# Optimization experiments

Measured on AMD Instinct MI355X. Metric: run time of the kernel, lower is better.

## Reference

```python
"""Hybrid decoder layer (Hymba-style parallel head groups) with DeepNorm post-normalisation.

Per layer:
  proj = x @ w_in                       one combined input projection, columns partitioned as
                                        [pool (1024) | hgrn q (1024) | hgrn f (1024) | hgrn i (1024) | hgrn out-gate (1024)]
  mixer A: causal multi-scale pooling (PoolFormer), 4 channel groups, trailing windows 2/4/8/16
  mixer B: HGRN2 gated linear recurrence with state expansion, 8 heads, dk = dv = 128, chunkwise
  mix  = concat([A, B]) @ w_out         one output projection
  x    = LayerNorm(alpha * x + mix)
  x    = LayerNorm(alpha * x + ConvFFN(x))   gated MLP with causal depthwise conv (width 3)
Input x: (BATCH, SEQ, D_MODEL) float32. Output: (BATCH, SEQ, D_MODEL).
"""
import jax, jax.numpy as jnp
from jax import lax

D_MODEL = 2048
BATCH = 2
SEQ = 4096
DEPTH = 1

POOL_WIDTH = D_MODEL // 2
POOL_WINDOWS = (2, 4, 8, 16)
N_POOL_GROUPS = len(POOL_WINDOWS)
POOL_GROUP_DIM = POOL_WIDTH // N_POOL_GROUPS
HGRN_WIDTH = D_MODEL - POOL_WIDTH
HGRN_DK = 128
HGRN_HEADS = HGRN_WIDTH // HGRN_DK
HGRN_DV = HGRN_WIDTH // HGRN_HEADS
HGRN_KEY_WIDTH = HGRN_HEADS * HGRN_DK
CHUNK = 64
IN_COLS = POOL_WIDTH + 2 * HGRN_KEY_WIDTH + 2 * HGRN_WIDTH
D_FF = 5632
CONV_WIDTH = 3
ALPHA = (2.0 * DEPTH) ** 0.25
BETA = (8.0 * DEPTH) ** -0.25
LN_EPS = 1e-5
RMS_EPS = 1e-6


def layer_norm(x, g, b):
    x32 = x.astype(jnp.float32)
    mu = jnp.mean(x32, axis=-1, keepdims=True)
    var = jnp.mean(jnp.square(x32 - mu), axis=-1, keepdims=True)
    y = (x32 - mu) * lax.rsqrt(var + LN_EPS) * g.astype(jnp.float32) + b.astype(jnp.float32)
    return y.astype(x.dtype)


def pool_mixer(u, pool_w, pool_b, pool_scale):
    """u: (B, S, POOL_WIDTH). Causal trailing-window mean (count excludes padding) minus token,
    then per-group linear map and per-channel scale."""
    B, S, _ = u.shape
    u32 = u.astype(jnp.float32).reshape(B, S, N_POOL_GROUPS, POOL_GROUP_DIM)
    cs = jnp.cumsum(u32, axis=1)
    pos = jnp.arange(S)
    pooled = []
    for gi, w in enumerate(POOL_WINDOWS):
        c = cs[:, :, gi]
        c_prev = jnp.pad(c, ((0, 0), (w, 0), (0, 0)))[:, :S]
        cnt = jnp.minimum(pos + 1, w).astype(jnp.float32)[None, :, None]
        pooled.append((c - c_prev) / cnt)
    pooled = jnp.stack(pooled, axis=2) - u32
    y = jnp.einsum('bsgc,gcd->bsgd', pooled.astype(u.dtype), pool_w) + pool_b
    return y.reshape(B, S, POOL_WIDTH) * pool_scale


def hgrn2_mixer(q, f_logit, v, gate, lb, g_norm):
    """HGRN2: f = lb + (1-lb)*sigmoid(f_logit); S_t = diag(f_t) S_{t-1} + (1-f_t) outer v_t;
    o_t = S_t^T q_t, per-head RMSNorm, output gate silu(gate). Chunkwise scan over CHUNK blocks."""
    B, S, _ = q.shape
    H, dk, dv, C = HGRN_HEADS, HGRN_DK, HGRN_DV, CHUNK
    n_chunks = S // C
    lb32 = lb.astype(jnp.float32)
    f = lb32 + (1.0 - lb32) * jax.nn.sigmoid(f_logit.astype(jnp.float32))
    log_f = jnp.log(f)
    k = 1.0 - f

    def to_chunks(t, d):
        return t.astype(jnp.float32).reshape(B, n_chunks, C, H, d).transpose(1, 0, 3, 2, 4)

    qc, kc, gc, vc = to_chunks(q, dk), to_chunks(k, dk), to_chunks(log_f, dk), to_chunks(v, dv)
    causal = jnp.tril(jnp.ones((C, C), dtype=bool))[:, :, None]

    def step(state, inp):
        qt, kt, gt, vt = inp
        b = jnp.cumsum(gt, axis=-2)
        o_inter = jnp.einsum('bhck,bhkv->bhcv', qt * jnp.exp(b), state)
        diff = b[:, :, :, None, :] - b[:, :, None, :, :]
        decay = jnp.exp(jnp.where(causal, diff, -jnp.inf))
        scores = jnp.einsum('bhtk,bhsk,bhtsk->bhts', qt, kt, decay)
        o_intra = jnp.einsum('bhts,bhsv->bhtv', scores, vt)
        b_last = b[:, :, -1:, :]
        new_state = (jnp.exp(b_last[:, :, 0, :])[..., None] * state
                     + jnp.einsum('bhsk,bhsv->bhkv', kt * jnp.exp(b_last - b), vt))
        return new_state, o_inter + o_intra

    s0 = jnp.zeros((B, H, dk, dv), jnp.float32)
    _, o = lax.scan(step, s0, (qc, kc, gc, vc))
    o = o.transpose(1, 0, 3, 2, 4).reshape(B, S, H, dv)
    o = o * lax.rsqrt(jnp.mean(jnp.square(o), axis=-1, keepdims=True) + RMS_EPS)
    o = o.reshape(B, S, H * dv) * g_norm.astype(jnp.float32)
    o = o * jax.nn.silu(gate.astype(jnp.float32))
    return o.astype(q.dtype)


def conv_ffn(h, w_up, conv_w, conv_b, w_down):
    """Gated MLP with causal depthwise conv (width 3) between up-projection and activation."""
    S = h.shape[1]
    u = h @ w_up
    up = jnp.pad(u, ((0, 0), (CONV_WIDTH - 1, 0), (0, 0)))
    uc = conv_b + sum(conv_w[j] * up[:, j:j + S] for j in range(CONV_WIDTH))
    g, val = jnp.split(uc, 2, axis=-1)
    return (jax.nn.silu(g) * val) @ w_down


def setup_inputs(seed: int = 0) -> dict:
    key = jax.random.key(seed)
    ks = jax.random.split(key, 20)
    L = DEPTH
    nrm = lambda k, shape: jax.random.normal(k, shape, jnp.float32)
    return {
        "x": nrm(ks[0], (BATCH, SEQ, D_MODEL)),
        "w_in": nrm(ks[1], (L, D_MODEL, IN_COLS)) * D_MODEL ** -0.5,
        "pool_w": nrm(ks[2], (L, N_POOL_GROUPS, POOL_GROUP_DIM, POOL_GROUP_DIM)) * POOL_GROUP_DIM ** -0.5,
        "pool_b": 0.02 * nrm(ks[3], (L, N_POOL_GROUPS, POOL_GROUP_DIM)),
        "pool_scale": 1.0 + 0.1 * nrm(ks[4], (L, POOL_WIDTH)),
        "hgrn_lb_logits": 1.0 + 0.5 * nrm(ks[5], (L + 1, HGRN_KEY_WIDTH)),
        "hgrn_g_norm": 1.0 + 0.02 * nrm(ks[6], (L, HGRN_WIDTH)),
        "w_out": nrm(ks[7], (L, D_MODEL, D_MODEL)) * D_MODEL ** -0.5 * BETA,
        "ln1_g": 1.0 + 0.02 * nrm(ks[8], (L, D_MODEL)),
        "ln1_b": 0.02 * nrm(ks[9], (L, D_MODEL)),
        "w_up": nrm(ks[10], (L, D_MODEL, 2 * D_FF)) * D_MODEL ** -0.5,
        "conv_w": nrm(ks[11], (L, CONV_WIDTH, 2 * D_FF)) * CONV_WIDTH ** -0.5,
        "conv_b": 0.02 * nrm(ks[12], (L, 2 * D_FF)),
        "w_down": nrm(ks[13], (L, D_FF, D_MODEL)) * D_FF ** -0.5 * BETA,
        "ln2_g": 1.0 + 0.02 * nrm(ks[14], (L, D_MODEL)),
        "ln2_b": 0.02 * nrm(ks[15], (L, D_MODEL)),
    }


def reference(x, w_in, pool_w, pool_b, pool_scale, hgrn_lb_logits, hgrn_g_norm, w_out,
              ln1_g, ln1_b, w_up, conv_w, conv_b, w_down, ln2_g, ln2_b):
    lb_all = jnp.cumsum(jax.nn.softmax(hgrn_lb_logits.astype(jnp.float32), axis=0), axis=0)
    for l in range(DEPTH):
        proj = x @ w_in[l]
        o1 = POOL_WIDTH
        o2 = o1 + HGRN_KEY_WIDTH
        o3 = o2 + HGRN_KEY_WIDTH
        o4 = o3 + HGRN_WIDTH
        u_pool = proj[..., :o1]
        q, f_logit, v, gate = proj[..., o1:o2], proj[..., o2:o3], proj[..., o3:o4], proj[..., o4:]
        a_out = pool_mixer(u_pool, pool_w[l], pool_b[l], pool_scale[l])
        b_out = hgrn2_mixer(q, f_logit, v, gate, lb_all[l], hgrn_g_norm[l])
        mix = jnp.concatenate([a_out, b_out], axis=-1) @ w_out[l]
        x = layer_norm(ALPHA * x + mix, ln1_g[l], ln1_b[l])
        x = layer_norm(ALPHA * x + conv_ffn(x, w_up[l], conv_w[l], conv_b[l], w_down[l]), ln2_g[l], ln2_b[l])
    return x
```

## Files before the change

### kernel.hip

```cpp
#include <hip/hip_runtime.h>
#include <hip/hip_cooperative_groups.h>
#include <cstdio>
#include <cstdint>
namespace cg = cooperative_groups;
namespace pg8 {
#define PG8_LAS __attribute__((address_space(3)))
typedef unsigned short bf16_t;
typedef short bf16x8 __attribute__((ext_vector_type(8)));
typedef float f32x4 __attribute__((ext_vector_type(4)));
typedef unsigned u32x4 __attribute__((ext_vector_type(4)));
constexpr int BM = 256, BK = 64, HALF = 128, HTB = HALF * BK * 2  , STAGE_BYTES = 8 * HTB, NXCD = 8, WGM = 8;

__host__ __device__ __forceinline__ int lds_byte(int r, int c) { const int st = (r >> 4) * 2 + (c >> 5), rr = r & 15, cc = c & 31, ob = rr * 64 + cc * 2; return st * 1024 + (ob ^ (((ob >> 9) & 1) << 5)); }
__host__ __device__ __forceinline__ void stage_rc(int b, int& R, int& C) { const int st = b / 1024, sb = b % 1024, swz = sb ^ (((sb >> 9) & 1) << 5); R = (st >> 1) * 16 + swz / 64; C = (st & 1) * 32 + (swz % 64) / 2; }
__host__ __device__ __forceinline__ int perm32(int rho) { const int n = rho >> 4, i = rho & 15; return 8 * (i >> 2) + 4 * n + (i & 3); }

struct Unit { int pm, pn; };
struct Gemm { const bf16_t* A; const bf16_t* Bt; int M, N, K, lda, apn; };

struct StaticOrder {
    int nM, nN, nwg, G, c;
    __host__ __device__ void init(int M, int N, int G_, int c_) { nM = M / BM; nN = N / BM; nwg = nM * nN; G = G_; c = c_; }
    __host__ __device__ bool next(int i, Unit& u) const {
        const long L = (long)i * G + c; if (L >= nwg) return false;
        int wgid = (int)L; { const int q = nwg / NXCD, r = nwg % NXCD, xcd = wgid % NXCD, off = wgid / NXCD; wgid = (xcd < r ? xcd * (q + 1) : r * (q + 1) + (xcd - r) * q) + off; }
        const int nig = WGM * nN, gid = wgid / nig, fm = gid * WGM, gsz = (nM - fm) < WGM ? (nM - fm) : WGM;
        u.pm = fm + ((wgid % nig) % gsz); u.pn = (wgid % nig) / gsz; return true;
    }
    __device__ __forceinline__ void a_ready(const Unit&) const {}
    __device__ __forceinline__ void done(const Unit&) const {}
};

__device__ __forceinline__ unsigned cvt_pk_bf16(float lo, float hi) { unsigned r; asm volatile("v_cvt_pk_bf16_f32 %0, %1, %2" : "=v"(r) : "v"(lo), "v"(hi)); return r; }
typedef float f32x2 __attribute__((ext_vector_type(2)));
template <class Epi, class Sched, bool ALIGN_EPI = false, bool SP2 = false>
__device__ __forceinline__ void gemm_phase(PG8_LAS unsigned char* lds, const Gemm g, const Sched& S, const Epi& E) {
    const int tid = threadIdx.x, wid = __builtin_amdgcn_readfirstlane(tid >> 6), lane = tid & 63, wr = wid >> 2, wc = wid & 3, fr = lane & 15, fq = lane >> 4;
    const int K = g.K, nt = K / BK;
    unsigned voffA[2], voffB[2];
#pragma unroll
    for (int i = 0; i < 2; ++i) { int R, C; stage_rc(tid * 16 + i * 8192, R, C); const int Rb = Epi::PERM ? ((R & ~31) + perm32(R & 31)) : R;
        voffA[i] = (unsigned)(R * g.lda + C) * 2u; voffB[i] = (unsigned)(Rb * K + C) * 2u; }
    const size_t kstep = (size_t)(BK * 2);
    const size_t hstepA = (size_t)HALF * g.lda * 2, hstepB = (size_t)HALF * K * 2;
    const size_t tstepA = 2 * hstepA, tstepB = 2 * hstepB, apnb = (size_t)g.apn * 2;
    const unsigned ldsw = (unsigned)wid * 1024u;
    const int aoff = lds_byte(wr * 64 + fr, fq * 8), boff = lds_byte(wc * 32 + fr, fq * 8);
#define PG8_SA(b, h) (((b) * 2 + (h)) * HTB)
#define PG8_SB(b, h) ((4 + (b) * 2 + (h)) * HTB)
#define PG8_STAGE(bufoff, gbase, voff) do { _Pragma("unroll") for (int _i = 0; _i < 2; ++_i) \
        __builtin_amdgcn_global_load_lds((const unsigned*)((const char*)(gbase) + (voff)[_i]), (PG8_LAS unsigned*)(lds + (bufoff) + ldsw + _i * 8192), 16, 0, 0); } while (0)
#define PG8_LDA(dst, b, h) do { _Pragma("unroll") for (int m = 0; m < 4; ++m) _Pragma("unroll") for (int k = 0; k < 2; ++k) dst[m][k] = *(const PG8_LAS bf16x8*)(lds + PG8_SA(b, h) + aoff + m * 2048 + k * 1024); } while (0)
#define PG8_LDB(dst, b, h) do { _Pragma("unroll") for (int n = 0; n < 2; ++n) _Pragma("unroll") for (int k = 0; k < 2; ++k) dst[n][k] = *(const PG8_LAS bf16x8*)(lds + PG8_SB(b, h) + boff + n * 2048 + k * 1024); } while (0)
#define PG8_MMA(ai, bj, At, Bt) do { __builtin_amdgcn_s_setprio(1); _Pragma("unroll") for (int m = 0; m < 4; ++m) _Pragma("unroll") for (int n = 0; n < 2; ++n) _Pragma("unroll") for (int k = 0; k < 2; ++k) \
        acc[ai][bj][m][n] = __builtin_amdgcn_mfma_f32_16x16x32_bf16(Bt[n][k], At[m][k], acc[ai][bj][m][n], 0, 0, 0); __builtin_amdgcn_s_setprio(0); } while (0)
#define PG8_WAIT_V(n) asm volatile("s_waitcnt vmcnt(" #n ")" ::: "memory")
#define PG8_WAIT_L(n) asm volatile("s_waitcnt lgkmcnt(" #n ")" ::: "memory")
#define PG8_BAR __builtin_amdgcn_s_barrier()
#define PG8_SCHED __builtin_amdgcn_sched_barrier(0)
    Unit cur, nxt; int ui = 0;
    if (!S.next(0, cur)) return;
    f32x4 acc[2][2][4][2];
#pragma unroll
    for (int a = 0; a < 2; ++a)
#pragma unroll
        for (int b = 0; b < 2; ++b)
#pragma unroll
            for (int m = 0; m < 4; ++m)
#pragma unroll
                for (int n = 0; n < 2; ++n) acc[a][b][m][n] = (f32x4){0.f, 0.f, 0.f, 0.f};
    bf16x8 At[4][2], B0[2][2], B1[2][2];
    const char* cA = (const char*)g.A + (size_t)cur.pm * tstepA + (size_t)cur.pn * apnb; const char* cB = (const char*)g.Bt + (size_t)cur.pn * tstepB;
    S.a_ready(cur);
    if constexpr (SP2) {
        PG8_STAGE(PG8_SB(0, 0), cB, voffB); PG8_STAGE(PG8_SB(0, 1), cB + hstepB, voffB); PG8_STAGE(PG8_SA(0, 0), cA, voffA); PG8_STAGE(PG8_SA(0, 1), cA + hstepA, voffA);
        if (wr == 1) PG8_BAR;
        PG8_WAIT_V(2); PG8_BAR;
        PG8_STAGE(PG8_SB(1, 0), cB + kstep, voffB); PG8_STAGE(PG8_SA(1, 0), cA + kstep, voffA); PG8_STAGE(PG8_SB(1, 1), cB + hstepB + kstep, voffB);
        PG8_WAIT_V(6); PG8_BAR;
    } else {
        PG8_STAGE(PG8_SB(0, 0), cB, voffB); PG8_STAGE(PG8_SA(0, 0), cA, voffA); PG8_STAGE(PG8_SB(0, 1), cB + hstepB, voffB); PG8_STAGE(PG8_SA(0, 1), cA + hstepA, voffA);
        if (wr == 1) PG8_BAR;
        PG8_WAIT_V(4); PG8_BAR;
        PG8_STAGE(PG8_SB(1, 0), cB + kstep, voffB); PG8_STAGE(PG8_SA(1, 0), cA + kstep, voffA); PG8_STAGE(PG8_SB(1, 1), cB + hstepB + kstep, voffB);
        PG8_WAIT_V(6); PG8_BAR;
    }
    for (;;) {
        const bool has_next = S.next(ui + 1, nxt);
        const char* nA = has_next ? (const char*)g.A + (size_t)nxt.pm * tstepA + (size_t)nxt.pn * apnb : cA; const char* nB = has_next ? (const char*)g.Bt + (size_t)nxt.pn * tstepB : cB;
        for (int t = 0; t < nt; t += 2) {
            const bool last = (t == nt - 2);
            const char* a1 = cA + (size_t)(t + 1) * kstep;
            const char* a2 = last ? nA : cA + (size_t)(t + 2) * kstep; const char* b2 = last ? nB : cB + (size_t)(t + 2) * kstep;
            const char* a3 = a2 + kstep; const char* b3 = b2 + kstep;
            if (last && has_next) S.a_ready(nxt);
            if constexpr (SP2) {
            PG8_LDB(B0, 0, 0); PG8_LDB(B1, 0, 1); PG8_SCHED; PG8_LDA(At, 0, 0); PG8_STAGE(PG8_SA(1, 1), a1 + hstepA, voffA);
            PG8_WAIT_V(8); PG8_WAIT_L(0); PG8_BAR; PG8_MMA(0, 0, At, B0); PG8_MMA(0, 1, At, B1); PG8_BAR; PG8_SCHED;
            PG8_LDA(At, 0, 1); PG8_STAGE(PG8_SB(0, 0), b2, voffB); PG8_STAGE(PG8_SB(0, 1), b2 + hstepB, voffB); PG8_STAGE(PG8_SA(0, 0), a2, voffA);
            PG8_WAIT_V(8); PG8_WAIT_L(0); PG8_BAR; PG8_MMA(1, 0, At, B0); PG8_MMA(1, 1, At, B1); PG8_BAR; PG8_SCHED;
            PG8_LDB(B0, 1, 0); PG8_LDB(B1, 1, 1); PG8_SCHED; PG8_LDA(At, 1, 0); PG8_STAGE(PG8_SA(0, 1), a2 + hstepA, voffA);
            PG8_WAIT_V(8); PG8_WAIT_L(0); PG8_BAR; PG8_MMA(0, 0, At, B0); PG8_MMA(0, 1, At, B1); PG8_BAR; PG8_SCHED;
            PG8_LDA(At, 1, 1); PG8_STAGE(PG8_SB(1, 0), b3, voffB); PG8_STAGE(PG8_SB(1, 1), b3 + hstepB, voffB); PG8_STAGE(PG8_SA(1, 0), a3, voffA);
            PG8_WAIT_V(8); PG8_WAIT_L(0); PG8_BAR; PG8_MMA(1, 0, At, B0); PG8_MMA(1, 1, At, B1); PG8_BAR; PG8_SCHED;
            } else {
            PG8_LDB(B0, 0, 0); PG8_SCHED; PG8_LDA(At, 0, 0); PG8_STAGE(PG8_SA(1, 1), a1 + hstepA, voffA);
            PG8_WAIT_L(8); PG8_BAR; PG8_WAIT_L(0); PG8_MMA(0, 0, At, B0); PG8_BAR; PG8_SCHED;
            PG8_LDB(B1, 0, 1); PG8_STAGE(PG8_SB(0, 0), b2, voffB);
            PG8_BAR; PG8_WAIT_L(0); PG8_MMA(0, 1, At, B1); PG8_BAR;
            PG8_LDA(At, 0, 1); PG8_STAGE(PG8_SA(0, 0), a2, voffA);
            PG8_BAR; PG8_WAIT_L(0); PG8_MMA(1, 0, At, B0); PG8_BAR; PG8_SCHED;
            PG8_STAGE(PG8_SB(0, 1), b2 + hstepB, voffB);
            PG8_WAIT_V(6); PG8_BAR; PG8_MMA(1, 1, At, B1); PG8_BAR;
            PG8_LDB(B0, 1, 0); PG8_SCHED; PG8_LDA(At, 1, 0); PG8_STAGE(PG8_SA(0, 1), a2 + hstepA, voffA);
            PG8_WAIT_L(8); PG8_BAR; PG8_WAIT_L(0); PG8_MMA(0, 0, At, B0); PG8_BAR; PG8_SCHED;
            PG8_LDB(B1, 1, 1); PG8_STAGE(PG8_SB(1, 0), b3, voffB);
            PG8_BAR; PG8_WAIT_L(0); PG8_MMA(0, 1, At, B1); PG8_BAR;
            PG8_LDA(At, 1, 1); PG8_STAGE(PG8_SA(1, 0), a3, voffA);
            PG8_BAR; PG8_WAIT_L(0); PG8_MMA(1, 0, At, B0); PG8_BAR; PG8_SCHED;
            PG8_STAGE(PG8_SB(1, 1), b3 + hstepB, voffB);
            PG8_WAIT_V(6); PG8_BAR; PG8_MMA(1, 1, At, B1); PG8_BAR;
            }
        }
        if constexpr (ALIGN_EPI) { if (wr == 0) PG8_BAR; }
        if constexpr (!Epi::AFTER_DRAIN) { E(acc, cur, wr, wc, fr, fq); S.done(cur); }
        if (!has_next) break;
#pragma unroll
        for (int a = 0; a < 2; ++a)
#pragma unroll
            for (int b = 0; b < 2; ++b)
#pragma unroll
                for (int m = 0; m < 4; ++m)
#pragma unroll
                    for (int n = 0; n < 2; ++n) acc[a][b][m][n] = (f32x4){0.f, 0.f, 0.f, 0.f};
        cur = nxt; cA = nA; cB = nB; ++ui;
        if constexpr (ALIGN_EPI) { if (wr == 1) PG8_BAR; }
    }
    PG8_WAIT_V(0);
    if constexpr (!ALIGN_EPI) { if (wr == 0) PG8_BAR; }
    PG8_BAR;
    if constexpr (Epi::AFTER_DRAIN) { E.fused(acc, cur, wr, wc, fr, fq, lds, wid, lane); S.done(cur); }
#undef PG8_SA
#undef PG8_SB
#undef PG8_STAGE
#undef PG8_LDA
#undef PG8_LDB
#undef PG8_MMA
#undef PG8_WAIT_V
#undef PG8_WAIT_L
#undef PG8_BAR
#undef PG8_SCHED
}
}
namespace pg8 {
__device__ __forceinline__ float sigmoidf_(float x) { return 1.0f / (1.0f + __expf(-x)); }
struct EpiInProj {
    static constexpr bool PERM = true, AFTER_DRAIN = false;
    bf16_t *UP, *Q, *V, *GT; float* G; const float* lbl;
    __device__ __forceinline__ void operator()(const f32x4 (&acc)[2][2][4][2], const Unit& u, int wr, int wc, int fr, int fq) const {
        const int sec = u.pn >> 2, colt = (u.pn & 3) * BM;
        const int row0 = u.pm * BM + wr * 64 + fr, col0 = colt + wc * 32 + 8 * fq;
        if (sec == 2) {
#pragma unroll
            for (int bj = 0; bj < 2; ++bj) {
                float lb[8];
#pragma unroll
                for (int e = 0; e < 8; ++e) { const int c = col0 + bj * HALF + e; lb[e] = 1.0f / (1.0f + __expf(lbl[1024 + c] - lbl[c])); }
#pragma unroll
                for (int ai = 0; ai < 2; ++ai)
#pragma unroll
                    for (int m = 0; m < 4; ++m) {
                        float* rowp = G + (size_t)(row0 + ai * HALF + m * 16) * 1024 + col0 + bj * HALF;
                        f32x4 o0, o1;
#pragma unroll
                        for (int e = 0; e < 4; ++e) {
                            o0[e] = __logf(lb[e] + (1.0f - lb[e]) * sigmoidf_(acc[ai][bj][m][0][e]));
                            o1[e] = __logf(lb[4 + e] + (1.0f - lb[4 + e]) * sigmoidf_(acc[ai][bj][m][1][e]));
                        }
                        *(f32x4*)rowp = o0; *(f32x4*)(rowp + 4) = o1;
                    }
            }
        } else {
            bf16_t* base = sec == 0 ? UP : (sec == 1 ? Q : (sec == 3 ? V : GT));
#pragma unroll
            for (int ai = 0; ai < 2; ++ai)
#pragma unroll
                for (int m = 0; m < 4; ++m) {
                    bf16_t* rowp = base + (size_t)(row0 + ai * HALF + m * 16) * 1024 + col0;
#pragma unroll
                    for (int bj = 0; bj < 2; ++bj) {
                        f32x4 v0 = acc[ai][bj][m][0], v1 = acc[ai][bj][m][1];
                        if (sec == 4) {
#pragma unroll
                            for (int e = 0; e < 4; ++e) { v0[e] = v0[e] * sigmoidf_(v0[e]); v1[e] = v1[e] * sigmoidf_(v1[e]); }
                        }
                        u32x4 w; w.x = cvt_pk_bf16(v0[0], v0[1]); w.y = cvt_pk_bf16(v0[2], v0[3]); w.z = cvt_pk_bf16(v1[0], v1[1]); w.w = cvt_pk_bf16(v1[2], v1[3]);
                        *(u32x4*)(rowp + bj * HALF) = w;
                    }
                }
        }
    }
};
struct EpiBf16 {
    static constexpr bool PERM = true, AFTER_DRAIN = false;
    bf16_t* O; int ldc; const float* bias; const float* scale;
    __device__ __forceinline__ void operator()(const f32x4 (&acc)[2][2][4][2], const Unit& u, int wr, int wc, int fr, int fq) const {
        const int row0 = u.pm * BM + wr * 64 + fr, col0 = u.pn * BM + wc * 32 + 8 * fq;
        f32x4 bv[2][2], sv[2][2];
#pragma unroll
        for (int bj = 0; bj < 2; ++bj)
#pragma unroll
            for (int n = 0; n < 2; ++n) {
                bv[bj][n] = bias ? *(const f32x4*)(bias + col0 + bj * HALF + 4 * n) : (f32x4){0.f, 0.f, 0.f, 0.f};
                sv[bj][n] = scale ? *(const f32x4*)(scale + col0 + bj * HALF + 4 * n) : (f32x4){1.f, 1.f, 1.f, 1.f};
            }
#pragma unroll
        for (int ai = 0; ai < 2; ++ai)
#pragma unroll
            for (int m = 0; m < 4; ++m) {
                bf16_t* rowp = O + (size_t)(row0 + ai * HALF + m * 16) * ldc + col0;
#pragma unroll
                for (int bj = 0; bj < 2; ++bj) {
                    const f32x4 v0 = (acc[ai][bj][m][0] + bv[bj][0]) * sv[bj][0], v1 = (acc[ai][bj][m][1] + bv[bj][1]) * sv[bj][1];
                    u32x4 w; w.x = cvt_pk_bf16(v0[0], v0[1]); w.y = cvt_pk_bf16(v0[2], v0[3]); w.z = cvt_pk_bf16(v1[0], v1[1]); w.w = cvt_pk_bf16(v1[2], v1[3]);
                    *(u32x4*)(rowp + bj * HALF) = w;
                }
            }
    }
};
struct EpiResF32 {
    static constexpr bool PERM = true, AFTER_DRAIN = false;
    const float* base; float* out; int ldc; float alpha;
    __device__ __forceinline__ void operator()(const f32x4 (&acc)[2][2][4][2], const Unit& u, int wr, int wc, int fr, int fq) const {
        const int row0 = u.pm * BM + wr * 64 + fr, col0 = u.pn * BM + wc * 32 + 8 * fq;
#pragma unroll
        for (int ai = 0; ai < 2; ++ai)
#pragma unroll
            for (int m = 0; m < 4; ++m) {
                const size_t off = (size_t)(row0 + ai * HALF + m * 16) * ldc + col0;
#pragma unroll
                for (int bj = 0; bj < 2; ++bj) {
                    const f32x4 b0 = *(const f32x4*)(base + off + bj * HALF), b1 = *(const f32x4*)(base + off + bj * HALF + 4);
                    *(f32x4*)(out + off + bj * HALF) = b0 * alpha + acc[ai][bj][m][0];
                    *(f32x4*)(out + off + bj * HALF + 4) = b1 * alpha + acc[ai][bj][m][1];
                }
            }
    }
};
}
#define LAS __attribute__((address_space(3)))
typedef unsigned short bf16;
typedef float f32x4 __attribute__((ext_vector_type(4)));
typedef float f32x2 __attribute__((ext_vector_type(2)));
typedef unsigned u32x4 __attribute__((ext_vector_type(4)));
typedef unsigned u32x2 __attribute__((ext_vector_type(2)));
typedef short bf16x8 __attribute__((ext_vector_type(8)));
constexpr int NT = 512, NWAVES = 8;
constexpr int SEQ = 4096, M = 8192, DM = 2048, INC = 5120, PW = 1024, HW_ = 1024, FF = 5632, FF2 = 11264, NH = 8, CH = 64, NCH = SEQ / CH;
constexpr int NUNIT = 2 * NH * NCH;
constexpr float ALPHA = 1.189207115002721f, LN_EPS = 1e-5f, RMS_EPS = 1e-6f;
constexpr size_t MiB = 1u << 20;
constexpr size_t WS_WDN = 1 * MiB, WS_WPOOL = 23 * MiB, WS_WIN = 24 * MiB, WS_WOUT = 44 * MiB, WS_WUP = 52 * MiB, WS_X1B = 96 * MiB;
constexpr size_t WS_XB = 128 * MiB  , WS_UP = 160 * MiB, WS_Q = 176 * MiB, WS_G = 192 * MiB, WS_V = 224 * MiB, WS_GT = 240 * MiB, WS_PL = 256 * MiB, WS_S = 272 * MiB, WS_DEC = 336 * MiB;
constexpr size_t WS_U = 128 * MiB  , WS_HH = 24 * MiB  ;
constexpr size_t WS_END = 337 * MiB;
constexpr int LDS_BYTES = 147456;

__device__ __forceinline__ unsigned pk2(float lo, float hi) { return pg8::cvt_pk_bf16(lo, hi); }
__device__ __forceinline__ float bf2f(unsigned short h) { return __uint_as_float((unsigned)h << 16); }
__device__ __forceinline__ float bflo(unsigned w) { return __uint_as_float(w << 16); }
__device__ __forceinline__ float bfhi(unsigned w) { return __uint_as_float(w & 0xffff0000u); }
__device__ __forceinline__ float wave_sum(float v) {
#pragma unroll
    for (int o = 1; o < 64; o <<= 1) v += __shfl_xor(v, o);
    return v;
}
__device__ __forceinline__ float expc(float x) { return __expf(fminf(x, 80.0f)); }

__device__ __forceinline__ void p0_transpose_item(const float* W, int K, int N, bf16* WT, int row_off, LAS float* scr, int item, int lane) {
    const int nblk = N / 32, kb = item / nblk, nb = item % nblk, k0 = 64 * kb, n0 = 32 * nb;
#pragma unroll 8
    for (int i = 0; i < 32; ++i) { const int kk = 2 * i + (lane >> 5); scr[kk * 33 + (lane & 31)] = W[(size_t)(k0 + kk) * N + n0 + (lane & 31)]; }
    asm volatile("s_waitcnt lgkmcnt(0)" ::: "memory");
    const int c = lane & 7;
#pragma unroll
    for (int j = 0; j < 4; ++j) { const int n = (lane >> 3) + 8 * j; const LAS float* s = scr + (8 * c) * 33 + n;
        u32x4 o; o.x = pk2(s[0 * 33], s[1 * 33]); o.y = pk2(s[2 * 33], s[3 * 33]); o.z = pk2(s[4 * 33], s[5 * 33]); o.w = pk2(s[6 * 33], s[7 * 33]);
        *(u32x4*)(WT + (size_t)(row_off + n0 + n) * K + k0 + 8 * c) = o; }
    asm volatile("s_waitcnt lgkmcnt(0)" ::: "memory");
}

__device__ __forceinline__ void ln_rows(const float* Y, float* Xo, bf16* Xb, const float* gam, const float* bet, int gw, int ngw, int lane) {
    for (int r = gw; r < M; r += ngw) {
        const f32x4* yr = (const f32x4*)(Y + (size_t)r * DM) + lane;
        f32x4 v[8]; float s = 0.f;
#pragma unroll
        for (int j = 0; j < 8; ++j) { v[j] = yr[64 * j]; s += (v[j].x + v[j].y) + (v[j].z + v[j].w); }
        const float mean = wave_sum(s) * (1.f / DM); float s2 = 0.f;
#pragma unroll
        for (int j = 0; j < 8; ++j) { v[j] = v[j] - mean; s2 += (v[j].x * v[j].x + v[j].y * v[j].y) + (v[j].z * v[j].z + v[j].w * v[j].w); }
        const float rstd = 1.0f / sqrtf(wave_sum(s2) * (1.f / DM) + LN_EPS);
        f32x4* xo = (f32x4*)(Xo + (size_t)r * DM) + lane;
        u32x2* xb = Xb ? (u32x2*)(Xb + (size_t)r * DM) + lane : nullptr;
#pragma unroll
        for (int j = 0; j < 8; ++j) {
            const f32x4 g4 = ((const f32x4*)gam)[lane + 64 * j], b4 = ((const f32x4*)bet)[lane + 64 * j];
            const f32x4 o = v[j] * rstd * g4 + b4;
            xo[64 * j] = o;
            if (Xb) { u32x2 w; w.x = pk2(o.x, o.y); w.y = pk2(o.z, o.w); xb[64 * j] = w; }
        }
    }
}

__device__ __forceinline__ void hgrn_pass1(LAS unsigned char* lds, const float* G, const bf16* V, float* S, float* DEC, int unit) {
    const int tid = threadIdx.x, lane = tid & 63, wid = tid >> 6, fr = lane & 15, fq = lane >> 4;
    const int bh = unit >> 6, n = unit & 63, b = bh >> 3, h = bh & 7;
    const size_t row0 = (size_t)b * SEQ + (size_t)n * CH; const int c0 = h * 128;
    LAS float* parts = (LAS float*)lds;
    LAS bf16* KT = (LAS bf16*)(lds + 2048);
    LAS bf16* VT = (LAS bf16*)(lds + 2048 + 128 * 144);
    const int k = tid & 127, qd = tid >> 7;
    float g[16], bb[16]; unsigned short vv[16];
#pragma unroll
    for (int i = 0; i < 16; ++i) g[i] = G[(row0 + 16 * qd + i) * 1024 + c0 + k];
#pragma unroll
    for (int i = 0; i < 16; ++i) vv[i] = V[(row0 + 16 * qd + i) * 1024 + c0 + k];
    float run = 0.f;
#pragma unroll
    for (int i = 0; i < 16; ++i) { run += g[i]; bb[i] = run; }
    parts[qd * 128 + k] = run;
    __syncthreads();
    float off = 0.f, tot = 0.f;
#pragma unroll
    for (int j = 0; j < 4; ++j) { const float p = parts[j * 128 + k]; if (j < qd) off += p; tot += p; }
    float kt[16];
#pragma unroll
    for (int i = 0; i < 16; ++i) kt[i] = (1.0f - __expf(g[i])) * expc(tot - (bb[i] + off));
    u32x4 w0, w1;
    w0.x = pk2(kt[0], kt[1]); w0.y = pk2(kt[2], kt[3]); w0.z = pk2(kt[4], kt[5]); w0.w = pk2(kt[6], kt[7]);
    w1.x = pk2(kt[8], kt[9]); w1.y = pk2(kt[10], kt[11]); w1.z = pk2(kt[12], kt[13]); w1.w = pk2(kt[14], kt[15]);
    *(LAS u32x4*)(KT + k * 72 + 16 * qd) = w0; *(LAS u32x4*)(KT + k * 72 + 16 * qd + 8) = w1;
    u32x4 x0, x1;
    x0.x = vv[0] | ((unsigned)vv[1] << 16); x0.y = vv[2] | ((unsigned)vv[3] << 16); x0.z = vv[4] | ((unsigned)vv[5] << 16); x0.w = vv[6] | ((unsigned)vv[7] << 16);
    x1.x = vv[8] | ((unsigned)vv[9] << 16); x1.y = vv[10] | ((unsigned)vv[11] << 16); x1.z = vv[12] | ((unsigned)vv[13] << 16); x1.w = vv[14] | ((unsigned)vv[15] << 16);
    *(LAS u32x4*)(VT + k * 72 + 16 * qd) = x0; *(LAS u32x4*)(VT + k * 72 + 16 * qd + 8) = x1;
    if (qd == 0) DEC[(size_t)unit * 128 + k] = __expf(tot);
    __syncthreads();
    bf16x8 a[2];
#pragma unroll
    for (int kk = 0; kk < 2; ++kk) a[kk] = *(const LAS bf16x8*)(KT + (16 * wid + fr) * 72 + kk * 32 + 8 * fq);
    float* Su = S + (size_t)unit * 16384;
#pragma unroll
    for (int vb = 0; vb < 8; ++vb) {
        f32x4 acc = {0.f, 0.f, 0.f, 0.f};
#pragma unroll
        for (int kk = 0; kk < 2; ++kk) { const bf16x8 bfr = *(const LAS bf16x8*)(VT + (16 * vb + fr) * 72 + kk * 32 + 8 * fq); acc = __builtin_amdgcn_mfma_f32_16x16x32_bf16(a[kk], bfr, acc, 0, 0, 0); }
        *(f32x4*)(Su + (size_t)(16 * vb + fr) * 128 + 16 * wid + 4 * fq) = acc;
    }
    __syncthreads();
}

__device__ __forceinline__ void hgrn_pass3(LAS unsigned char* lds, const float* G, const bf16* Q, const bf16* V, const bf16* GT, const float* S, const float* gnorm, bf16* MIX, int unit) {
    const int tid = threadIdx.x, lane = tid & 63, wid = tid >> 6, fr = lane & 15, fq = lane >> 4;
    const int bh = unit >> 6, n = unit & 63, b = bh >> 3, h = bh & 7;
    const size_t row0 = (size_t)b * SEQ + (size_t)n * CH; const int c0 = h * 128;
    LAS float* parts = (LAS float*)lds;
    LAS float* EM = (LAS float*)(lds + 2048);
    LAS bf16* QM = (LAS bf16*)(lds + 3072);
    LAS bf16* KM = (LAS bf16*)(lds + 20480);
    LAS bf16* VT = (LAS bf16*)(lds + 37888);
    LAS bf16* P = (LAS bf16*)(lds + 56320);
    LAS bf16* ST = (LAS bf16*)(lds + 65536);
    LAS float* O = (LAS float*)(lds + 65536);
    const int k = tid & 127, qd = tid >> 7;
    float g[16], bb[16]; unsigned short qq[16], vv[16];
#pragma unroll
    for (int i = 0; i < 16; ++i) g[i] = G[(row0 + 16 * qd + i) * 1024 + c0 + k];
#pragma unroll
    for (int i = 0; i < 16; ++i) qq[i] = Q[(row0 + 16 * qd + i) * 1024 + c0 + k];
#pragma unroll
    for (int i = 0; i < 16; ++i) vv[i] = V[(row0 + 16 * qd + i) * 1024 + c0 + k];
    float run = 0.f;
#pragma unroll
    for (int i = 0; i < 16; ++i) { run += g[i]; bb[i] = run; }
    parts[qd * 128 + k] = run;
    __syncthreads();
    float off = 0.f;
#pragma unroll
    for (int j = 0; j < 4; ++j) { const float p = parts[j * 128 + k]; if (j < qd) off += p; }
    const float mref = parts[k] + parts[128 + k];
#pragma unroll
    for (int i = 0; i < 16; ++i) {
        const float bf = bb[i] + off; const int t = 16 * qd + i;
        const float qm = bf2f(qq[i]) * expc(bf - mref), km = (1.0f - __expf(g[i])) * expc(mref - bf);
        QM[t * 136 + k] = (bf16)(pk2(qm, 0.f) & 0xffffu); KM[t * 136 + k] = (bf16)(pk2(km, 0.f) & 0xffffu);
    }
    u32x4 x0, x1;
    x0.x = vv[0] | ((unsigned)vv[1] << 16); x0.y = vv[2] | ((unsigned)vv[3] << 16); x0.z = vv[4] | ((unsigned)vv[5] << 16); x0.w = vv[6] | ((unsigned)vv[7] << 16);
    x1.x = vv[8] | ((unsigned)vv[9] << 16); x1.y = vv[10] | ((unsigned)vv[11] << 16); x1.z = vv[12] | ((unsigned)vv[13] << 16); x1.w = vv[14] | ((unsigned)vv[15] << 16);
    *(LAS u32x4*)(VT + k * 72 + 16 * qd) = x0; *(LAS u32x4*)(VT + k * 72 + 16 * qd + 8) = x1;
    if (qd == 0) EM[k] = __expf(mref);
    __syncthreads();
    const float* Su = S + (size_t)unit * 16384;
#pragma unroll
    for (int j = 0; j < 8; ++j) {
        const int idx = tid + NT * j, v = idx >> 5, k4 = (idx & 31) * 4;
        const f32x4 s = *(const f32x4*)(Su + v * 128 + k4); const f32x4 em = *(const LAS f32x4*)(EM + k4);
        u32x2 w; w.x = pk2(s.x * em.x, s.y * em.y); w.y = pk2(s.z * em.z, s.w * em.w);
        *(LAS u32x2*)(ST + v * 136 + k4) = w;
    }
    {
        const int tb = wid >> 1;
        bf16x8 aq[4];
#pragma unroll
        for (int kk = 0; kk < 4; ++kk) aq[kk] = *(const LAS bf16x8*)(QM + (16 * tb + fr) * 136 + kk * 32 + 8 * fq);
#pragma unroll
        for (int j = 0; j < 2; ++j) {
            const int sb = 2 * (wid & 1) + j;
            f32x4 acc = {0.f, 0.f, 0.f, 0.f};
            if (sb <= tb) {
#pragma unroll
                for (int kk = 0; kk < 4; ++kk) { const bf16x8 bk = *(const LAS bf16x8*)(KM + (16 * sb + fr) * 136 + kk * 32 + 8 * fq); acc = __builtin_amdgcn_mfma_f32_16x16x32_bf16(aq[kk], bk, acc, 0, 0, 0); }
            }
            const int s = 16 * sb + fr;
#pragma unroll
            for (int r = 0; r < 4; ++r) { const int t = 16 * tb + 4 * fq + r; const float pv = (s <= t) ? acc[r] : 0.f; P[t * 72 + s] = (bf16)(pk2(pv, 0.f) & 0xffffu); }
        }
    }
    __syncthreads();
    f32x4 oacc[4];
    {
        bf16x8 bs[4], bv[2];
#pragma unroll
        for (int kk = 0; kk < 4; ++kk) bs[kk] = *(const LAS bf16x8*)(ST + (16 * wid + fr) * 136 + kk * 32 + 8 * fq);
#pragma unroll
        for (int kk = 0; kk < 2; ++kk) bv[kk] = *(const LAS bf16x8*)(VT + (16 * wid + fr) * 72 + kk * 32 + 8 * fq);
#pragma unroll
        for (int tb = 0; tb < 4; ++tb) {
            f32x4 acc = {0.f, 0.f, 0.f, 0.f};
#pragma unroll
            for (int kk = 0; kk < 4; ++kk) { const bf16x8 aq = *(const LAS bf16x8*)(QM + (16 * tb + fr) * 136 + kk * 32 + 8 * fq); acc = __builtin_amdgcn_mfma_f32_16x16x32_bf16(aq, bs[kk], acc, 0, 0, 0); }
#pragma unroll
            for (int kk = 0; kk < 2; ++kk) { const bf16x8 ap = *(const LAS bf16x8*)(P + (16 * tb + fr) * 72 + kk * 32 + 8 * fq); acc = __builtin_amdgcn_mfma_f32_16x16x32_bf16(ap, bv[kk], acc, 0, 0, 0); }
            oacc[tb] = acc;
        }
    }
    __syncthreads();
#pragma unroll
    for (int tb = 0; tb < 4; ++tb)
#pragma unroll
        for (int r = 0; r < 4; ++r) O[(16 * tb + 4 * fq + r) * 132 + 16 * wid + fr] = oacc[tb][r];
    __syncthreads();
    {
        const int t = tid >> 3, seg = tid & 7;
        f32x4 o[4]; float ss = 0.f;
#pragma unroll
        for (int j = 0; j < 4; ++j) { o[j] = *(const LAS f32x4*)(O + t * 132 + 16 * seg + 4 * j); ss += (o[j].x * o[j].x + o[j].y * o[j].y) + (o[j].z * o[j].z + o[j].w * o[j].w); }
        ss += __shfl_xor(ss, 1); ss += __shfl_xor(ss, 2); ss += __shfl_xor(ss, 4);
        const float r = 1.0f / sqrtf(ss * (1.0f / 128.0f) + RMS_EPS);
        const int c = c0 + 16 * seg;
        const u32x4 g0 = *(const u32x4*)(GT + (row0 + t) * 1024 + c), g1 = *(const u32x4*)(GT + (row0 + t) * 1024 + c + 8);
        const unsigned gw[8] = {g0.x, g0.y, g0.z, g0.w, g1.x, g1.y, g1.z, g1.w};
        unsigned ow[8];
#pragma unroll
        for (int j = 0; j < 4; ++j) {
            const f32x4 gn = *(const f32x4*)(gnorm + c + 4 * j);
            const float y0 = o[j].x * r * gn.x * bflo(gw[2 * j]), y1 = o[j].y * r * gn.y * bfhi(gw[2 * j]);
            const float y2 = o[j].z * r * gn.z * bflo(gw[2 * j + 1]), y3 = o[j].w * r * gn.w * bfhi(gw[2 * j + 1]);
            ow[2 * j] = pk2(y0, y1); ow[2 * j + 1] = pk2(y2, y3);
        }
        bf16* dst = MIX + (row0 + t) * DM + 1024 + c;
        *(u32x4*)dst = (u32x4){ow[0], ow[1], ow[2], ow[3]}; *(u32x4*)(dst + 8) = (u32x4){ow[4], ow[5], ow[6], ow[7]};
    }
    __syncthreads();
}

struct Args { const float* in[16]; float* out; unsigned char* ws; };
__global__ void __launch_bounds__(NT, 2) fwd_mega(Args a) {
    extern __shared__ __attribute__((aligned(16))) unsigned char lds_raw[];
    LAS unsigned char* lds = (LAS unsigned char*)lds_raw;
    cg::grid_group grid = cg::this_grid();
    const int tid = threadIdx.x, lane = tid & 63, wave = __builtin_amdgcn_readfirstlane(tid >> 6);
    const int G_ = gridDim.x, bx = blockIdx.x;
    const int gw = bx * NWAVES + wave, ngw = G_ * NWAVES;
    const int gt = bx * NT + tid, ngt = G_ * NT;
    const float *x = a.in[0], *w_in = a.in[1], *pool_w = a.in[2], *pool_b = a.in[3], *pool_scale = a.in[4], *lbl = a.in[5], *gnorm = a.in[6], *w_out = a.in[7],
                *ln1_g = a.in[8], *ln1_b = a.in[9], *w_up = a.in[10], *conv_w = a.in[11], *conv_b = a.in[12], *w_down = a.in[13], *ln2_g = a.in[14], *ln2_b = a.in[15];
    unsigned char* ws = a.ws; float* out = a.out;
    bf16 *Wdn = (bf16*)(ws + WS_WDN), *Wpool = (bf16*)(ws + WS_WPOOL), *Win = (bf16*)(ws + WS_WIN), *Wout = (bf16*)(ws + WS_WOUT), *Wup = (bf16*)(ws + WS_WUP), *X1B = (bf16*)(ws + WS_X1B);
    bf16 *XB = (bf16*)(ws + WS_XB), *MIX = (bf16*)(ws + WS_XB), *UP = (bf16*)(ws + WS_UP), *Qb = (bf16*)(ws + WS_Q), *Vb = (bf16*)(ws + WS_V), *GT = (bf16*)(ws + WS_GT), *PL = (bf16*)(ws + WS_PL);
    float *Gf = (float*)(ws + WS_G), *Sst = (float*)(ws + WS_S), *DEC = (float*)(ws + WS_DEC);
    bf16 *U = (bf16*)(ws + WS_U), *HH = (bf16*)(ws + WS_HH);

    {
        LAS float* scr = (LAS float*)(lds + wave * 16384);
        constexpr int I_IN = (DM / 64) * (INC / 32), I_OUT = (DM / 64) * (DM / 32), I_UP = (DM / 64) * (FF2 / 32), I_DN = (FF / 64) * (DM / 32), I_PL = (256 / 64) * (256 / 32);
        constexpr int NITEMS = I_IN + I_OUT + I_UP + I_DN + 4 * I_PL;
        for (int it = gw; it < NITEMS; it += ngw) {
            int r = it;
            if (r < I_IN) { p0_transpose_item(w_in, DM, INC, Win, 0, scr, r, lane); continue; } r -= I_IN;
            if (r < I_OUT) { p0_transpose_item(w_out, DM, DM, Wout, 0, scr, r, lane); continue; } r -= I_OUT;
            if (r < I_UP) { p0_transpose_item(w_up, DM, FF2, Wup, 0, scr, r, lane); continue; } r -= I_UP;
            if (r < I_DN) { p0_transpose_item(w_down, FF, DM, Wdn, 0, scr, r, lane); continue; } r -= I_DN;
            { const int gi = r / I_PL; p0_transpose_item(pool_w + (size_t)gi * 65536, 256, 256, Wpool, gi * 256, scr, r % I_PL, lane); }
        }
        for (int i = gt; i < M * DM / 8; i += ngt) {
            const f32x4 v0 = ((const f32x4*)x)[2 * i], v1 = ((const f32x4*)x)[2 * i + 1];
            ((u32x4*)XB)[i] = (u32x4){pk2(v0.x, v0.y), pk2(v0.z, v0.w), pk2(v1.x, v1.y), pk2(v1.z, v1.w)};
        }
    }
    grid.sync();
    {
        pg8::Gemm g{XB, Win, M, INC, DM, DM, 0}; pg8::StaticOrder S; S.init(M, INC, G_, bx);
        pg8::EpiInProj E{UP, Qb, Vb, GT, Gf, lbl};
        pg8::gemm_phase<pg8::EpiInProj, pg8::StaticOrder, true, true>(lds, g, S, E);
    }
    grid.sync();
    {
        for (int it = gt; it < M * 128; it += ngt) {
            const int row = it >> 7, c8 = (it & 127) * 8, gi = c8 >> 8, w = 2 << gi, t = row & (SEQ - 1), nw = (t + 1 < w) ? t + 1 : w;
            float s[8] = {0.f, 0.f, 0.f, 0.f, 0.f, 0.f, 0.f, 0.f}; float u0[8];
            for (int j = 0; j < nw; ++j) {
                const u32x4 q = *(const u32x4*)(UP + (size_t)(row - j) * 1024 + c8);
                const float f[8] = {bflo(q.x), bfhi(q.x), bflo(q.y), bfhi(q.y), bflo(q.z), bfhi(q.z), bflo(q.w), bfhi(q.w)};
#pragma unroll
                for (int e = 0; e < 8; ++e) { s[e] += f[e]; if (j == 0) u0[e] = f[e]; }
            }
            const float inv = 1.0f / (float)nw;
            *(u32x4*)(PL + (size_t)row * 1024 + c8) = (u32x4){pk2(s[0] * inv - u0[0], s[1] * inv - u0[1]), pk2(s[2] * inv - u0[2], s[3] * inv - u0[3]),
                                                              pk2(s[4] * inv - u0[4], s[5] * inv - u0[5]), pk2(s[6] * inv - u0[6], s[7] * inv - u0[7])};
        }
        for (int u = bx; u < NUNIT; u += G_) hgrn_pass1(lds, Gf, Vb, Sst, DEC, u);
    }
    grid.sync();
    {
        for (int it = gt; it < 16 * 8192; it += ngt) {
            const int bh = it >> 13, e2 = it & 8191, k = (2 * e2) & 127;
            f32x2* p = (f32x2*)(Sst + (size_t)bh * 64 * 16384) + e2; const float* d = DEC + (size_t)bh * 64 * 128 + k;
            f32x2 run = {0.f, 0.f};
#pragma unroll 8
            for (int n = 0; n < NCH; ++n) { const f32x2 t = p[(size_t)n * 8192]; const f32x2 dd = *(const f32x2*)(d + n * 128); p[(size_t)n * 8192] = run; run = dd * run + t; }
        }
        pg8::Gemm g{PL, Wpool, M, PW, 256, PW, 256}; pg8::StaticOrder S; S.init(M, PW, G_, bx);
        pg8::EpiBf16 E{MIX, DM, pool_b, pool_scale};
        pg8::gemm_phase<pg8::EpiBf16, pg8::StaticOrder, true, true>(lds, g, S, E);
    }
    grid.sync();
    for (int u = bx; u < NUNIT; u += G_) hgrn_pass3(lds, Gf, Qb, Vb, GT, Sst, gnorm, MIX, u);
    grid.sync();
    {
        pg8::Gemm g{MIX, Wout, M, DM, DM, DM, 0}; pg8::StaticOrder S; S.init(M, DM, G_, bx);
        pg8::EpiResF32 E{x, out, DM, ALPHA};
        pg8::gemm_phase<pg8::EpiResF32, pg8::StaticOrder, true, true>(lds, g, S, E);
    }
    grid.sync();
    ln_rows(out, out, X1B, ln1_g, ln1_b, gw, ngw, lane);
    grid.sync();
    {
        pg8::Gemm g{X1B, Wup, M, FF2, DM, DM, 0}; pg8::StaticOrder S; S.init(M, FF2, G_, bx);
        pg8::EpiBf16 E{U, FF2, nullptr, nullptr};
        pg8::gemm_phase<pg8::EpiBf16, pg8::StaticOrder, true, true>(lds, g, S, E);
    }
    grid.sync();
    {
        constexpr int NCW = FF / 512, NSEG = M / 8;
        for (int wi = gw; wi < NCW * NSEG; wi += ngw) {
            const int cw = wi % NCW, seg = wi / NCW, c = (cw * 64 + lane) * 8, r0 = seg * 8, t0 = r0 & (SEQ - 1);
            float wg[3][8], wv[3][8], cbg[8], cbv[8];
#pragma unroll
            for (int j = 0; j < 3; ++j)
#pragma unroll
                for (int e = 0; e < 8; ++e) { wg[j][e] = conv_w[(size_t)j * FF2 + c + e]; wv[j][e] = conv_w[(size_t)j * FF2 + FF + c + e]; }
#pragma unroll
            for (int e = 0; e < 8; ++e) { cbg[e] = conv_b[c + e]; cbv[e] = conv_b[FF + c + e]; }
            float pg[2][8], pv[2][8];
#pragma unroll
            for (int j = 0; j < 2; ++j) {
                if (t0 - 2 + j >= 0) {
                    const u32x4 qg = *(const u32x4*)(U + (size_t)(r0 - 2 + j) * FF2 + c), qv = *(const u32x4*)(U + (size_t)(r0 - 2 + j) * FF2 + FF + c);
                    const float fg[8] = {bflo(qg.x), bfhi(qg.x), bflo(qg.y), bfhi(qg.y), bflo(qg.z), bfhi(qg.z), bflo(qg.w), bfhi(qg.w)};
                    const float fv[8] = {bflo(qv.x), bfhi(qv.x), bflo(qv.y), bfhi(qv.y), bflo(qv.z), bfhi(qv.z), bflo(qv.w), bfhi(qv.w)};
#pragma unroll
                    for (int e = 0; e < 8; ++e) { pg[j][e] = fg[e]; pv[j][e] = fv[e]; }
                } else {
#pragma unroll
                    for (int e = 0; e < 8; ++e) { pg[j][e] = 0.f; pv[j][e] = 0.f; }
                }
            }
#pragma unroll
            for (int i = 0; i < 8; ++i) {
                const u32x4 qg = *(const u32x4*)(U + (size_t)(r0 + i) * FF2 + c), qv = *(const u32x4*)(U + (size_t)(r0 + i) * FF2 + FF + c);
                const float fg[8] = {bflo(qg.x), bfhi(qg.x), bflo(qg.y), bfhi(qg.y), bflo(qg.z), bfhi(qg.z), bflo(qg.w), bfhi(qg.w)};
                const float fv[8] = {bflo(qv.x), bfhi(qv.x), bflo(qv.y), bfhi(qv.y), bflo(qv.z), bfhi(qv.z), bflo(qv.w), bfhi(qv.w)};
                float hv[8];
#pragma unroll
                for (int e = 0; e < 8; ++e) {
                    const float gc = cbg[e] + wg[0][e] * pg[0][e] + wg[1][e] * pg[1][e] + wg[2][e] * fg[e];
                    const float vc = cbv[e] + wv[0][e] * pv[0][e] + wv[1][e] * pv[1][e] + wv[2][e] * fv[e];
                    hv[e] = gc / (1.0f + __expf(-gc)) * vc;
                    pg[0][e] = pg[1][e]; pg[1][e] = fg[e]; pv[0][e] = pv[1][e]; pv[1][e] = fv[e];
                }
                *(u32x4*)(HH + (size_t)(r0 + i) * FF + c) = (u32x4){pk2(hv[0], hv[1]), pk2(hv[2], hv[3]), pk2(hv[4], hv[5]), pk2(hv[6], hv[7])};
            }
        }
    }
    grid.sync();
    {
        pg8::Gemm g{HH, Wdn, M, DM, FF, FF, 0}; pg8::StaticOrder S; S.init(M, DM, G_, bx);
        pg8::EpiResF32 E{out, out, DM, ALPHA};
        pg8::gemm_phase<pg8::EpiResF32, pg8::StaticOrder, true, true>(lds, g, S, E);
    }
    grid.sync();
    ln_rows(out, out, nullptr, ln2_g, ln2_b, gw, ngw, lane);
}

extern "C" void kernel_launch(void* const* d_in, const int* in_sizes, int n_in, void* d_out, int out_size, void* d_ws, size_t ws_size, hipStream_t stream) {
    static int grid = 0;
    if (grid == 0) {
        if (n_in != 16 || in_sizes[0] != M * DM || out_size != M * DM || ws_size < WS_END) { fprintf(stderr, "kernel_launch: unexpected shapes/ws (n_in %d, ws %zu)\n", n_in, ws_size); grid = -1; return; }
        int dev = 0, cus = 0, per_cu = 0;
        hipGetDevice(&dev); hipDeviceGetAttribute(&cus, hipDeviceAttributeMultiprocessorCount, dev);
        hipFuncSetAttribute((const void*)fwd_mega, hipFuncAttributeMaxDynamicSharedMemorySize, LDS_BYTES);
        hipOccupancyMaxActiveBlocksPerMultiprocessor(&per_cu, (const void*)fwd_mega, NT, LDS_BYTES);
        if (per_cu < 1) { fprintf(stderr, "kernel_launch: occupancy query says %d blocks/CU\n", per_cu); per_cu = 1; }
        if (per_cu > 1) per_cu = 1;
        grid = cus * per_cu;
    }
    if (grid < 0) return;
    Args a{};
    for (int i = 0; i < 16; ++i) a.in[i] = (const float*)d_in[i];
    a.out = (float*)d_out; a.ws = (unsigned char*)d_ws;
    void* args[] = {&a};
    hipError_t e = hipLaunchCooperativeKernel((const void*)fwd_mega, dim3(grid), dim3(NT), args, LDS_BYTES, stream);
    if (e != hipSuccess) fprintf(stderr, "cooperative launch failed: %s (grid %d)\n", hipGetErrorString(e), grid);
}
```

Baseline: 1.339 ms.

## Replace cooperative grid.sync with hierarchical per-XCD atomic barrier

Swaps the cooperative-groups grid.sync calls between the fused phases for a custom two-level barrier. Each block first arrives on a counter for its own XCD; the last arrival per XCD then joins a top-level counter across XCDs, and a generation word releases the waiters. The aim is to cut the cross-die traffic and latency of the ten or so grid-wide syncs in the megakernel. The risks are that the barrier counters live at the start of the workspace, which may alias other buffers, and that a spin timeout could break out without real synchronisation.

```diff
diff --git a/kernel.hip b/kernel.hip
--- a/kernel.hip
+++ b/kernel.hip
@@ -475,6 +475,68 @@
     __syncthreads();
 }
 
+
+#define XB_TMO      128
+#define XB_XCNT(j)  (256  + 64 * (j))
+#define XB_XSUB(j)  (1280 + 64 * (j))
+#define XB_XGEN(j)  (2304 + 64 * (j))
+#define XB_TOP      3328
+#define XB_TOPGEN   3392
+#define XCD_BAR_WORDS 3456
+#define XB_SPIN_CAP (1u << 18)
+__device__ __forceinline__ unsigned xb_ld(unsigned* p)              { return __hip_atomic_load(p, __ATOMIC_RELAXED, __HIP_MEMORY_SCOPE_AGENT); }
+__device__ __forceinline__ unsigned xb_add(unsigned* p, unsigned v) { return __hip_atomic_fetch_add(p, v, __ATOMIC_RELAXED, __HIP_MEMORY_SCOPE_AGENT); }
+__device__ __forceinline__ unsigned xb_xcc_id() { return (unsigned)__builtin_amdgcn_s_getreg((3 << 11) | 20) & 0xFu; }
+#define XB_SPIN(cond, bar) do { unsigned _sp = 0; while (cond) { __builtin_amdgcn_s_sleep(1); \
+    if ((++_sp & 255u) == 0u) { if (xb_ld(&(bar)[XB_TMO])) break; if (_sp > XB_SPIN_CAP) { atomicAdd(&(bar)[XB_TMO], 1u); break; } } } } while (0)
+struct XcdBarrier { unsigned* bar; unsigned x; volatile LAS unsigned* st; };
+__device__ __forceinline__ XcdBarrier xcd_barrier_post(unsigned* bar, volatile LAS unsigned* st) {
+    XcdBarrier b; b.bar = bar; b.x = xb_xcc_id(); b.st = st;
+    if (threadIdx.x == 0) (void)xb_add(&bar[XB_XCNT(b.x)], 1u);
+    return b;
+}
+__device__ __forceinline__ void xcd_barrier_complete(unsigned* bar, unsigned x, unsigned& nloc, unsigned& nx) {
+    const unsigned G = gridDim.x * gridDim.y * gridDim.z;
+    unsigned sum, cnt, mine, sp = 0u;
+    for (;;) {
+        sum = 0u; cnt = 0u; mine = 0u;
+#pragma unroll
+        for (unsigned j = 0; j < 16; ++j) { const unsigned c = xb_ld(&bar[XB_XCNT(j)]); sum += c; cnt += (c > 0u) ? 1u : 0u; mine = (j == x) ? c : mine; }
+        if (sum == G) break;
+        __builtin_amdgcn_s_sleep(1);
+        if ((++sp & 255u) == 0u) { if (xb_ld(&bar[XB_TMO])) break; if (sp > XB_SPIN_CAP) { atomicAdd(&bar[XB_TMO], 1u); break; } }
+    }
+    nloc = mine > 0u ? mine : 1u; nx = cnt > 0u ? cnt : 1u;
+}
+__device__ __forceinline__ void xcd_barrier(const XcdBarrier& b) {
+    asm volatile("s_waitcnt vmcnt(0)" ::: "memory");
+    __syncthreads();
+    if (threadIdx.x == 0) {
+        unsigned* bar = b.bar;
+        __builtin_amdgcn_s_waitcnt(0);
+        unsigned nloc = b.st[0], nx = b.st[1];
+        if (nloc == 0u) { xcd_barrier_complete(bar, b.x, nloc, nx); b.st[0] = nloc; b.st[1] = nx; }
+        const unsigned old = xb_add(&bar[XB_XSUB(b.x)], 1u);
+        const unsigned gen = old / nloc;
+        if (old + 1u == (gen + 1u) * nloc) {
+            __builtin_amdgcn_fence(__ATOMIC_RELEASE, "agent");
+            asm volatile("s_waitcnt vmcnt(0)" ::: "memory");
+            const unsigned og = xb_add(&bar[XB_TOP], 1u);
+            const unsigned tg = og / nx;
+            if (og + 1u == (tg + 1u) * nx) xb_add(&bar[XB_TOPGEN], 1u);
+            else XB_SPIN(xb_ld(&bar[XB_TOPGEN]) == tg, bar);
+            __builtin_amdgcn_fence(__ATOMIC_ACQUIRE, "agent");
+            xb_add(&bar[XB_XGEN(b.x)], 1u);
+            asm volatile("s_waitcnt vmcnt(0)" ::: "memory");
+        } else {
+            XB_SPIN(xb_ld(&bar[XB_XGEN(b.x)]) == gen, bar);
+            __builtin_amdgcn_fence(__ATOMIC_ACQUIRE, "agent");
+            asm volatile("s_waitcnt vmcnt(0)" ::: "memory");
+        }
+    }
+    __syncthreads();
+}
+
 struct Args { const float* in[16]; float* out; unsigned char* ws; };
 __global__ void __launch_bounds__(NT, 2) fwd_mega(Args a) {
     extern __shared__ __attribute__((aligned(16))) unsigned char lds_raw[];
@@ -492,6 +554,11 @@
     float *Gf = (float*)(ws + WS_G), *Sst = (float*)(ws + WS_S), *DEC = (float*)(ws + WS_DEC);
     bf16 *U = (bf16*)(ws + WS_U), *HH = (bf16*)(ws + WS_HH);
 
+    volatile LAS unsigned* MISC = (volatile LAS unsigned*)(lds + 131072 + 12288);
+    if (tid < 16) MISC[tid] = 0u;
+    unsigned* barw = (unsigned*)ws;
+    if (bx == 0) for (int i = tid; i < XCD_BAR_WORDS; i += NT) __hip_atomic_store(barw + i, 0u, __ATOMIC_RELAXED, __HIP_MEMORY_SCOPE_AGENT);
+    __syncthreads();
     {
         LAS float* scr = (LAS float*)(lds + wave * 16384);
         constexpr int I_IN = (DM / 64) * (INC / 32), I_OUT = (DM / 64) * (DM / 32), I_UP = (DM / 64) * (FF2 / 32), I_DN = (FF / 64) * (DM / 32), I_PL = (256 / 64) * (256 / 32);
@@ -510,12 +577,13 @@
         }
     }
     grid.sync();
+    const XcdBarrier xbar = xcd_barrier_post(barw, MISC);
     {
         pg8::Gemm g{XB, Win, M, INC, DM, DM, 0}; pg8::StaticOrder S; S.init(M, INC, G_, bx);
         pg8::EpiInProj E{UP, Qb, Vb, GT, Gf, lbl};
         pg8::gemm_phase<pg8::EpiInProj, pg8::StaticOrder, true, true>(lds, g, S, E);
     }
-    grid.sync();
+    xcd_barrier(xbar);
     {
         for (int it = gt; it < M * 128; it += ngt) {
             const int row = it >> 7, c8 = (it & 127) * 8, gi = c8 >> 8, w = 2 << gi, t = row & (SEQ - 1), nw = (t + 1 < w) ? t + 1 : w;
@@ -532,7 +600,7 @@
         }
         for (int u = bx; u < NUNIT; u += G_) hgrn_pass1(lds, Gf, Vb, Sst, DEC, u);
     }
-    grid.sync();
+    xcd_barrier(xbar);
     {
         for (int it = gt; it < 16 * 8192; it += ngt) {
             const int bh = it >> 13, e2 = it & 8191, k = (2 * e2) & 127;
@@ -545,23 +613,23 @@
         pg8::EpiBf16 E{MIX, DM, pool_b, pool_scale};
         pg8::gemm_phase<pg8::EpiBf16, pg8::StaticOrder, true, true>(lds, g, S, E);
     }
-    grid.sync();
+    xcd_barrier(xbar);
     for (int u = bx; u < NUNIT; u += G_) hgrn_pass3(lds, Gf, Qb, Vb, GT, Sst, gnorm, MIX, u);
-    grid.sync();
+    xcd_barrier(xbar);
     {
         pg8::Gemm g{MIX, Wout, M, DM, DM, DM, 0}; pg8::StaticOrder S; S.init(M, DM, G_, bx);
         pg8::EpiResF32 E{x, out, DM, ALPHA};
         pg8::gemm_phase<pg8::EpiResF32, pg8::StaticOrder, true, true>(lds, g, S, E);
     }
-    grid.sync();
+    xcd_barrier(xbar);
     ln_rows(out, out, X1B, ln1_g, ln1_b, gw, ngw, lane);
-    grid.sync();
+    xcd_barrier(xbar);
     {
         pg8::Gemm g{X1B, Wup, M, FF2, DM, DM, 0}; pg8::StaticOrder S; S.init(M, FF2, G_, bx);
         pg8::EpiBf16 E{U, FF2, nullptr, nullptr};
         pg8::gemm_phase<pg8::EpiBf16, pg8::StaticOrder, true, true>(lds, g, S, E);
     }
-    grid.sync();
+    xcd_barrier(xbar);
     {
         constexpr int NCW = FF / 512, NSEG = M / 8;
         for (int wi = gw; wi < NCW * NSEG; wi += ngw) {
@@ -604,13 +672,13 @@
             }
         }
     }
-    grid.sync();
+    xcd_barrier(xbar);
     {
         pg8::Gemm g{HH, Wdn, M, DM, FF, FF, 0}; pg8::StaticOrder S; S.init(M, DM, G_, bx);
         pg8::EpiResF32 E{out, out, DM, ALPHA};
         pg8::gemm_phase<pg8::EpiResF32, pg8::StaticOrder, true, true>(lds, g, S, E);
     }
-    grid.sync();
+    xcd_barrier(xbar);
     ln_rows(out, out, nullptr, ln2_g, ln2_b, gw, ngw, lane);
 }
 
```

New measurement: 1.118 ms. 1.2x faster.
